# Kernel tuning notes

Measured on AMD Instinct MI355X. Metric: run time of the kernel, lower is better.

The kernel has to match this reference:

```python
import jax, jax.numpy as jnp
from jax import lax
import numpy as np

D_MODEL = 1024
BATCH = 8
SEQ = 4096
DEPTH = 2

HEAD_DIM = 64
ROPE_THETA = 500000.0
PARTIAL_ROT = HEAD_DIM // 4
NORM_EPS = 1e-6
Q_BLOCK = 128

NSA_HEADS = 8
NSA_GROUPS = 2
NSA_REP = NSA_HEADS // NSA_GROUPS
CMP_LEN = 32
CMP_STRIDE = 16
CMP_HID = 4 * HEAD_DIM
SLC_LEN = 64
SLC_TOPK = 16
WIN = 512
NSA_Q_BLOCK = 32

FOX_HEADS = 8

MLA_HEADS = 8
MLA_Q_LORA = 384
MLA_KV_LORA = 256
MLA_NOPE = 64
MLA_ROPE = 32
MLA_V = 64

D_FF = 2816
CONV_W = 3

NSA_W = NSA_HEADS * HEAD_DIM
NSA_KV_W = NSA_GROUPS * HEAD_DIM
FOX_W = FOX_HEADS * HEAD_DIM
MLA_W = MLA_HEADS * MLA_V

IN_SIZES = (
    NSA_W,
    6 * NSA_KV_W,
    3 * NSA_HEADS,
    3 * FOX_W,
    FOX_HEADS,
    MLA_Q_LORA,
    MLA_KV_LORA,
    MLA_ROPE,
    3 * D_MODEL,
)
N_IN = NSA_W + 6 * NSA_KV_W + 3 * NSA_HEADS + 3 * FOX_W + FOX_HEADS + MLA_Q_LORA + MLA_KV_LORA + MLA_ROPE + 3 * D_MODEL


def rms_norm(x, g):
    xf = x.astype(jnp.float32)
    y = xf * lax.rsqrt(jnp.mean(xf * xf, axis=-1, keepdims=True) + NORM_EPS)
    return (y * g.astype(jnp.float32)).astype(x.dtype)


def rotary(x, positions, rot_dim):
    half = rot_dim // 2
    inv_freq = ROPE_THETA ** (-jnp.arange(half, dtype=jnp.float32) / half)
    ang = positions.astype(jnp.float32)[..., None] * inv_freq
    ang = ang.reshape(ang.shape[:2] + (1,) * (x.ndim - 3) + (half,))
    cos, sin = jnp.cos(ang), jnp.sin(ang)
    xr = x[..., :rot_dim].astype(jnp.float32)
    x1, x2 = xr[..., :half], xr[..., half:]
    rot = jnp.concatenate([x1 * cos - x2 * sin, x2 * cos + x1 * sin], axis=-1).astype(x.dtype)
    return jnp.concatenate([rot, x[..., rot_dim:]], axis=-1)


def masked_softmax(s, mask):
    s = jnp.where(mask, s.astype(jnp.float32), -jnp.inf)
    m = jnp.max(s, axis=-1, keepdims=True)
    m = jnp.where(jnp.isfinite(m), m, 0.0)
    p = jnp.exp(s - m)
    return p / jnp.maximum(jnp.sum(p, axis=-1, keepdims=True), 1e-30)


def causal_attention_blocked(q, k, v, scale, log_decay=None):
    B, S, H, _ = q.shape
    dv = v.shape[-1]
    k_pos = jnp.arange(S)
    F = None if log_decay is None else jnp.transpose(log_decay, (0, 2, 1))

    def block(i):
        t0 = i * Q_BLOCK
        qb = lax.dynamic_slice_in_dim(q, t0, Q_BLOCK, axis=1)
        s = jnp.einsum('bqhd,bshd->bhqs', qb, k).astype(jnp.float32) * scale
        if F is not None:
            fq = lax.dynamic_slice_in_dim(F, t0, Q_BLOCK, axis=2)
            s = s + fq[..., None] - F[:, :, None, :]
        q_pos = t0 + jnp.arange(Q_BLOCK)
        p = masked_softmax(s, k_pos[None, :] <= q_pos[:, None])
        return jnp.einsum('bhqs,bshd->bqhd', p.astype(v.dtype), v)

    out = lax.map(block, jnp.arange(S // Q_BLOCK))
    return jnp.moveaxis(out, 0, 1).reshape(B, S, H, dv)


def nsa_mixer(q, kv, gate_logits, positions, pe_k, w1_k, w2_k, pe_v, w1_v, w2_v):
    B, S, _ = q.shape
    G, R, Dh = NSA_GROUPS, NSA_REP, HEAD_DIM
    scale = Dh ** -0.5
    q = q.reshape(B, S, G, R, Dh)
    k_cmp, v_cmp, k_slc, v_slc, k_win, v_win = [t.reshape(B, S, G, Dh) for t in jnp.split(kv, 6, axis=-1)]

    n_cmp = (S - CMP_LEN) // CMP_STRIDE + 1
    blk_idx = CMP_STRIDE * np.arange(n_cmp)[:, None] + np.arange(CMP_LEN)[None, :]

    def compress(t, pe, w1, w2):
        blocks = t[:, blk_idx] + pe[:, None, :]
        blocks = jnp.transpose(blocks, (0, 1, 3, 2, 4)).reshape(B, n_cmp, G, CMP_LEN * Dh)
        return jax.nn.gelu(blocks @ w1) @ w2

    kc = compress(k_cmp, pe_k, w1_k, w2_k)
    vc = compress(v_cmp, pe_v, w1_v, w2_v)
    t_np = np.arange(S)
    cmp_end = CMP_STRIDE * np.arange(n_cmp) + CMP_LEN - 1
    s_cmp = jnp.einsum('bsgrd,bngd->bgrsn', q, kc).astype(jnp.float32) * scale
    p_cmp = masked_softmax(s_cmp, cmp_end[None, :] <= t_np[:, None])
    o_cmp = jnp.einsum('bgrsn,bngd->bsgrd', p_cmp.astype(vc.dtype), vc)

    n_slc = S // SLC_LEN
    c0 = CMP_STRIDE * np.arange(n_cmp)[:, None]
    s0 = SLC_LEN * np.arange(n_slc)[None, :]
    overlap = np.clip(np.minimum(c0 + CMP_LEN, s0 + SLC_LEN) - np.maximum(c0, s0), 0, None) / CMP_LEN
    imp = jnp.einsum('bgrsn,nj->bgsj', p_cmp, jnp.asarray(overlap, jnp.float32))
    cur = t_np // SLC_LEN
    j = np.arange(n_slc)
    forced = (j[None, :] == 0) | (j[None, :] == cur[:, None]) | (j[None, :] == cur[:, None] - 1)
    future = j[None, :] > cur[:, None]
    imp = jnp.where(forced, 1e9, jnp.where(future, -1e9, imp))
    n_top = min(SLC_TOPK, n_slc)
    _, sel = lax.top_k(imp, n_top)

    q_r = rotary(q, positions, PARTIAL_ROT)
    k_slc = rotary(k_slc, positions, PARTIAL_ROT)
    k_win = rotary(k_win, positions, PARTIAL_ROT)
    k_slc_b = jnp.transpose(k_slc.reshape(B, n_slc, SLC_LEN, G, Dh), (0, 3, 1, 2, 4))
    v_slc_b = jnp.transpose(v_slc.reshape(B, n_slc, SLC_LEN, G, Dh), (0, 3, 1, 2, 4))
    pad = ((0, 0), (WIN, 0), (0, 0), (0, 0))
    k_win_p = jnp.pad(k_win, pad)
    v_win_p = jnp.pad(v_win, pad)
    b_ix = jnp.arange(B)[:, None, None, None]
    g_ix = jnp.arange(G)[None, :, None, None]
    QB = NSA_Q_BLOCK

    def block(i):
        t0 = i * QB
        qb = lax.dynamic_slice_in_dim(q_r, t0, QB, axis=1)
        tq = t0 + jnp.arange(QB)
        idx = lax.dynamic_slice_in_dim(sel, t0, QB, axis=2)
        kg = k_slc_b[b_ix, g_ix, idx]
        vg = v_slc_b[b_ix, g_ix, idx]
        s = jnp.einsum('bqgrd,bgqnld->bgrqnl', qb, kg).astype(jnp.float32) * scale
        s_pos = idx[..., None] * SLC_LEN + jnp.arange(SLC_LEN)
        m_sel = (s_pos <= tq[None, None, :, None, None]).reshape(B, G, 1, QB, n_top * SLC_LEN)
        p = masked_softmax(s.reshape(B, G, R, QB, n_top * SLC_LEN), m_sel)
        o_s = jnp.einsum('bgrqk,bgqkd->bqgrd', p.astype(vg.dtype), vg.reshape(B, G, QB, n_top * SLC_LEN, Dh))
        kw = lax.dynamic_slice_in_dim(k_win_p, t0, QB + WIN, axis=1)
        vw = lax.dynamic_slice_in_dim(v_win_p, t0, QB + WIN, axis=1)
        s_w = jnp.einsum('bqgrd,bkgd->bgrqk', qb, kw).astype(jnp.float32) * scale
        kpos = t0 - WIN + jnp.arange(QB + WIN)
        diff = tq[:, None] - kpos[None, :]
        m_win = (kpos[None, :] >= 0) & (diff >= 0) & (diff < WIN)
        p_w = masked_softmax(s_w, m_win)
        o_w = jnp.einsum('bgrqk,bkgd->bqgrd', p_w.astype(vw.dtype), vw)
        return o_s, o_w

    o_slc, o_win = lax.map(block, jnp.arange(S // QB))
    o_slc = jnp.moveaxis(o_slc, 0, 1).reshape(B, S, G, R, Dh)
    o_win = jnp.moveaxis(o_win, 0, 1).reshape(B, S, G, R, Dh)
    g = jax.nn.sigmoid(gate_logits.astype(jnp.float32)).astype(q.dtype).reshape(B, S, G, R, 3)
    o = g[..., 0:1] * o_cmp + g[..., 1:2] * o_slc + g[..., 2:3] * o_win
    return o.reshape(B, S, NSA_W)


def fox_mixer(qkv, f_logits, b_forget):
    B, S, _ = qkv.shape
    q, k, v = [t.reshape(B, S, FOX_HEADS, HEAD_DIM) for t in jnp.split(qkv, 3, axis=-1)]
    log_f = jax.nn.log_sigmoid(f_logits.astype(jnp.float32) + b_forget.astype(jnp.float32))
    F = jnp.cumsum(log_f, axis=1)
    o = causal_attention_blocked(q, k, v, HEAD_DIM ** -0.5, F)
    return o.reshape(B, S, FOX_W)


def mla_mixer(c_q, c_kv, k_rope, positions, q_norm, w_uq, kv_norm, w_ukv):
    B, S, _ = c_q.shape
    H = MLA_HEADS
    q = (rms_norm(c_q, q_norm) @ w_uq).reshape(B, S, H, MLA_NOPE + MLA_ROPE)
    kv = (rms_norm(c_kv, kv_norm) @ w_ukv).reshape(B, S, H, MLA_NOPE + MLA_V)
    q_nope, q_pe = q[..., :MLA_NOPE], rotary(q[..., MLA_NOPE:], positions, MLA_ROPE)
    k_nope, v = kv[..., :MLA_NOPE], kv[..., MLA_NOPE:]
    k_pe = rotary(k_rope, positions, MLA_ROPE)
    qf = jnp.concatenate([q_nope, q_pe], axis=-1)
    kf = jnp.concatenate([k_nope, jnp.broadcast_to(k_pe[:, :, None, :], (B, S, H, MLA_ROPE))], axis=-1)
    o = causal_attention_blocked(qf, kf, v, (MLA_NOPE + MLA_ROPE) ** -0.5)
    return o.reshape(B, S, MLA_W)


def hybrid_mixer(x, positions, norm, w_in, b_forget, pe_k, w1_k, w2_k, pe_v, w1_v, w2_v,
                 q_norm, w_uq, kv_norm, w_ukv, w_br_nsa, w_br_fox, w_br_mla, w_out):
    B, S, D = x.shape
    h = rms_norm(x, norm)
    proj = h @ w_in
    (nsa_q, nsa_kv, nsa_g, fox_qkv, fox_f, mla_cq, mla_ckv, mla_kr, merge_g) = jnp.split(
        proj, np.cumsum(IN_SIZES)[:-1].tolist(), axis=-1)
    o_nsa = nsa_mixer(nsa_q, nsa_kv, nsa_g, positions, pe_k, w1_k, w2_k, pe_v, w1_v, w2_v)
    o_fox = fox_mixer(fox_qkv, fox_f, b_forget)
    o_mla = mla_mixer(mla_cq, mla_ckv, mla_kr, positions, q_norm, w_uq, kv_norm, w_ukv)
    gates = jax.nn.sigmoid(merge_g.astype(jnp.float32)).astype(x.dtype).reshape(B, S, 3, D)
    merged = (gates[:, :, 0] * (o_nsa @ w_br_nsa)
              + gates[:, :, 1] * (o_fox @ w_br_fox)
              + gates[:, :, 2] * (o_mla @ w_br_mla))
    return merged @ w_out


def conv_ffn(x, norm, w_up, conv_w, conv_b, w_down):
    S = x.shape[1]
    h = rms_norm(x, norm)
    u, v = jnp.split(h @ w_up, 2, axis=-1)
    up = jnp.pad(u, ((0, 0), (CONV_W - 1, 0), (0, 0)))
    uc = sum(conv_w[k] * up[:, k:k + S] for k in range(CONV_W)) + conv_b
    return (jax.nn.silu(uc) * v) @ w_down


def setup_inputs(seed: int = 0) -> dict:
    key = jax.random.key(seed)
    ks = jax.random.split(key, 32)
    f32 = jnp.float32
    L = DEPTH

    def nrm(i, shape, scale):
        return jax.random.normal(ks[i], shape, f32) * scale

    x = nrm(0, (BATCH, SEQ, D_MODEL), 1.0)
    positions = (jax.random.randint(ks[1], (BATCH, 1), 0, 1024, dtype=jnp.int32)
                 + jnp.arange(SEQ, dtype=jnp.int32)[None, :])
    return {
        "x": x,
        "positions": positions,
        "mix_norm": 1.0 + nrm(2, (L, D_MODEL), 0.02),
        "w_in": nrm(3, (L, D_MODEL, N_IN), D_MODEL ** -0.5),
        "b_forget": jax.random.uniform(ks[4], (L, FOX_HEADS), f32, 2.0, 6.0),
        "cmp_pe_k": nrm(5, (L, CMP_LEN, HEAD_DIM), 0.1),
# ... rest of the reference not shown
```

## Files before the change

kernel.hip:

```cpp
#include <hip/hip_runtime.h>
#include <hip/hip_cooperative_groups.h>
#include <stdint.h>
#include <stdio.h>
#include <type_traits>
namespace cg = cooperative_groups;

#ifndef ONE_LAUNCH
#define ONE_LAUNCH 1

#endif

#define DI __device__ __forceinline__
typedef unsigned short bf16_t;
typedef short bf16x8 __attribute__((ext_vector_type(8)));
typedef float f32x4 __attribute__((ext_vector_type(4)));
typedef float f32x16 __attribute__((ext_vector_type(16)));
typedef float f32x2 __attribute__((ext_vector_type(2)));
typedef __bf16 bfx2 __attribute__((ext_vector_type(2)));
typedef unsigned u32x4 __attribute__((ext_vector_type(4)));
typedef unsigned u32x2 __attribute__((ext_vector_type(2)));
typedef unsigned long long u64;

constexpr int T_ = 32768, S_ = 4096, NB_ = 8, D_ = 1024, DFF_ = 2816, NIN_ = 6592;
constexpr float EPS_ = 1e-6f;
// ... 290 lines not shown
    const int idx = it * 64 + lane, r = idx / CPR, c = idx % CPR;
    __builtin_nontemporal_store(*(const u32x4*)(stg + r * LD + c * 8), (u32x4*)(dst + (size_t)r * ld + c * 8));
  }
}
template <bool SWAP> DI void inproj_tile(const Params& p, int layer, int tm, int tn, bf16_t* smem) {
  const bf16_t* wl = (const bf16_t*)(p.ws + O_W) + (size_t)layer * W_LAYER;
  f32x4 acc[8][4]; zero_acc<8, 4>(acc);
  RowPtr ap{(const bf16_t*)(p.ws + O_XG) + (size_t)tm * 256 * D_, (size_t)D_}, bp{wl + W_IN + (size_t)tn * 256 * D_, (size_t)D_};
  gemm_main<8, 4, SWAP>(acc, ap, 64, bp, 64, 16, smem);
  const int lane = TIDX() & 63, wid = TIDX() >> 6, wm = wid >> 2, wn = wid & 3, l15 = lane & 15, quad = lane >> 4;
  const float* ssq = (const float*)(p.ws + O_SSQ);
  bf16_t* stg = smem + wid * STG_WAVE;
  const int trow0 = tm * 256 + wm * 128;
  if constexpr (!SWAP) {
    bf16_t* dst; int hh, hd;
    if (tn == 4) { dst = (bf16_t*)(p.ws + (wn < 2 ? O_VSLCT : O_VWINT)); hh = 2; hd = wn & 1; } else { dst = (bf16_t*)(p.ws + O_FOXVT); hh = 8; hd = (tn - 9) * 4 + wn; }
    constexpr int VLD = 136;
#pragma unroll
    for (int i = 0; i < 8; ++i) {
      const int t0 = trow0 + i * 16 + quad * 4;
      float rs[4];
#pragma unroll
      for (int r = 0; r < 4; ++r) rs[r] = rstd_from16(ssq + (size_t)(t0 + r) * 16, 1.f / 1024.f);
#pragma unroll
      for (int j = 0; j < 4; ++j)
        *(u32x2*)(stg + (j * 16 + l15) * VLD + i * 16 + quad * 4) = (u32x2){pk2(acc[i][j][0] * rs[0], acc[i][j][1] * rs[1]), pk2(acc[i][j][2] * rs[2], acc[i][j][3] * rs[3])};
    }
    const int b = trow0 >> 12, s0 = trow0 & 4095;
    stage_out<64, 128, VLD>(stg, dst + ((size_t)(b * hh + hd) * 64) * S_ + s0, (size_t)S_, lane);
  } else {
    const int slab = tn * 4 + wn;
    if (slab == 54) {
#pragma unroll
      for (int i = 0; i < 8; ++i) {
        const int t = trow0 + i * 16 + l15; const float rs = rstd_from16(ssq + (size_t)t * 16, 1.f / 1024.f);
        float* gt = (float*)(p.ws + O_GATES) + (size_t)t * 24; float* lf = (float*)(p.ws + O_LOGF) + (size_t)t * 8;
#pragma unroll
        for (int r = 0; r < 4; ++r) gt[quad * 4 + r] = sigmoidf_(acc[i][0][r] * rs);
        if (quad < 2) {
#pragma unroll
          for (int r = 0; r < 4; ++r) gt[16 + quad * 4 + r] = sigmoidf_(acc[i][1][r] * rs);
        } else {
#pragma unroll
          for (int r = 0; r < 4; ++r) { const int h = (quad - 2) * 4 + r; const float xx = acc[i][1][r] * rs + p.b_forget[layer * 8 + h]; lf[h] = fminf(xx, 0.f) - log1pf(__expf(-fabsf(xx))); }
        }
        const float* rp = (const float*)(p.ws + O_ROPE16) + (size_t)t * 32 + quad * 8; float o1[4], o2[4];
#pragma unroll
        for (int r = 0; r < 4; ++r) { const float cs = rp[2 * r], sn = rp[2 * r + 1], x1 = acc[i][2][r] * rs, x2 = acc[i][3][r] * rs; o1[r] = x1 * cs - x2 * sn; o2[r] = x2 * cs + x1 * sn; }
        bf16_t* kp = (bf16_t*)(p.ws + O_MLAKPE) + (size_t)t * 32 + quad * 4;
        *(u32x2*)kp = (u32x2){pk2(o1[0], o1[1]), pk2(o1[2], o1[3])}; *(u32x2*)(kp + 16) = (u32x2){pk2(o2[0], o2[1]), pk2(o2[2], o2[3])};
      }
    } else if (slab != 55) {
      bf16_t* dbuf; int dld, dcol, kind = 0; float qs = 1.f; int cslot = 0;
      if (slab < 8) { dbuf = (bf16_t*)(p.ws + O_NSAQ); dld = 512; dcol = slab * 64; qs = QS64_; }
      else if (slab < 12) { dbuf = (bf16_t*)(p.ws + O_KVCMP); dld = 256; dcol = (slab - 8) * 64; }
      else if (slab < 16) { dbuf = (bf16_t*)(p.ws + (slab < 14 ? O_KSLC : O_KWIN)); dld = 128; dcol = (slab & 1) * 64; kind = 1; }
      else if (slab < 28) { dbuf = (bf16_t*)(p.ws + O_FOXQ); dld = 512; dcol = (slab - 20) * 64; qs = QS64_; }
      else if (slab < 36) { dbuf = (bf16_t*)(p.ws + O_FOXK); dld = 512; dcol = (slab - 28) * 64; }
      else if (slab < 50) { dbuf = (bf16_t*)(p.ws + O_CQ); dld = 384; dcol = (slab - 44) * 64; kind = 2; cslot = slab - 44; }
      else { dbuf = (bf16_t*)(p.ws + O_CKV); dld = 256; dcol = (slab - 50) * 64; kind = 2; cslot = 8 + slab - 50; }
#pragma unroll
      for (int i = 0; i < 8; ++i) {
        const int row = i * 16 + l15, t = trow0 + row; const float rs = rstd_from16(ssq + (size_t)t * 16, 1.f / 1024.f) * qs;
        if (kind == 1) {
          const float* rp = (const float*)(p.ws + O_ROPE8) + (size_t)t * 16 + (quad & 1) * 8;
          f32x4 v, o;
#pragma unroll
          for (int r = 0; r < 4; ++r) { v[r] = acc[i][0][r] * rs; o[r] = __shfl_xor(v[r], 32); }
#pragma unroll
          for (int r = 0; r < 4; ++r) { const float cs = rp[2 * r], sn = rp[2 * r + 1]; v[r] = quad < 2 ? v[r] * cs - o[r] * sn : v[r] * cs + o[r] * sn; }
          stage4(stg, row, quad * 4, v, 1.f);
        } else stage4(stg, row, quad * 4, acc[i][0], rs);
#pragma unroll
        for (int j = 1; j < 4; ++j) stage4(stg, row, j * 16 + quad * 4, acc[i][j], rs);
        if (kind == 2) {
          float s = 0.f;
#pragma unroll
          for (int j = 0; j < 4; ++j) { const f32x4 a = acc[i][j] * rs; s += a[0] * a[0] + a[1] * a[1] + a[2] * a[2] + a[3] * a[3]; }
          s += __shfl_xor(s, 16); s += __shfl_xor(s, 32);
          if (quad == 0) ((float*)(p.ws + O_CSSQ))[(size_t)t * 16 + cslot] = s;
        }
      }
      stage_out<128, 64, STG_LD>(stg, dbuf + (size_t)trow0 * dld + dcol, (size_t)dld, lane);
    }
  }
  __syncthreads();
}
DI void phase_inproj(const Params& p, int layer, unsigned char* smem) {
  xcd_tiles(16, 14, [&](int tm, int tn) {
    const bool vt = (tn == 4 || tn == 9 || tn == 10);
    if (vt) inproj_tile<false>(p, layer, tm, tn, (bf16_t*)smem); else inproj_tile<true>(p, layer, tm, tn, (bf16_t*)smem);
  });
}

template <int KIND> DI void mlaup_tile(const Params& p, int layer, int tm, int tn, bf16_t* smem) {
  const bf16_t* wl = (const bf16_t*)(p.ws + O_W) + (size_t)layer * W_LAYER;
  f32x4 acc[8][4]; zero_acc<8, 4>(acc);
  constexpr int K = KIND == 0 ? 384 : 256;
  RowPtr ap{KIND == 0 ? (const bf16_t*)(p.ws + O_CQ) + (size_t)tm * 256 * 384 : (const bf16_t*)(p.ws + O_CKV) + (size_t)tm * 256 * 256, (size_t)K};
  RowPtr bp{KIND == 0 ? wl + W_UQ + (size_t)tn * 256 * 384 : wl + W_UKV + (size_t)(tn - 3) * 256 * 256, (size_t)K};
  gemm_main<8, 4, KIND != 2>(acc, ap, 64, bp, 64, K / 64, smem);
  const int lane = TIDX() & 63, wid = TIDX() >> 6, wm = wid >> 2, wn = wid & 3, l15 = lane & 15, quad = lane >> 4;
  const float* cssq = (const float*)(p.ws + O_CSSQ);
  bf16_t* stg = smem + wid * STG_WAVE; const int trow0 = tm * 256 + wm * 128;
  if constexpr (KIND == 2) {
    bf16_t* dst = (bf16_t*)(p.ws + O_MLAVT); const int h = (tn - 5) * 4 + wn;
    constexpr int VLD = 136;
#pragma unroll
    for (int i = 0; i < 8; ++i) {
      asm volatile("" ::: "memory");
      const int t0 = trow0 + i * 16 + quad * 4; float rs[4];
#pragma unroll
      for (int r = 0; r < 4; ++r) { const float* c = cssq + (size_t)(t0 + r) * 16 + 8; rs[r] = rsqrtf((c[0] + c[1] + c[2] + c[3]) * (1.f / 256.f) + EPS_); }
#pragma unroll
      for (int j = 0; j < 4; ++j)
        *(u32x2*)(stg + (j * 16 + l15) * VLD + i * 16 + quad * 4) = (u32x2){pk2(acc[i][j][0] * rs[0], acc[i][j][1] * rs[1]), pk2(acc[i][j][2] * rs[2], acc[i][j][3] * rs[3])};
    }
    stage_out<64, 128, VLD>(stg, dst + ((size_t)((trow0 >> 12) * 8 + h) * 64) * S_ + (trow0 & 4095), (size_t)S_, lane);
  } else if constexpr (KIND == 1) {
#pragma unroll
    for (int i = 0; i < 8; ++i) {
      asm volatile("" ::: "memory");
      const int row = i * 16 + l15, t = trow0 + row; const float* c = cssq + (size_t)t * 16;
      const float rs = rsqrtf((c[8] + c[9] + c[10] + c[11]) * (1.f / 256.f) + EPS_);
#pragma unroll
      for (int j = 0; j < 4; ++j) stage4(stg, row, j * 16 + quad * 4, acc[i][j], rs);
    }
    stage_out<128, 64, STG_LD>(stg, (bf16_t*)(p.ws + O_MLAKN) + (size_t)trow0 * 512 + (tn - 3) * 256 + wn * 64, (size_t)512, lane);
  } else {
    const int n0 = tn * 256 + wn * 64, ph = n0 % 96;
#pragma unroll
    for (int i = 0; i < 8; ++i) {
      asm volatile("" ::: "memory");
      const int row = i * 16 + l15, t = trow0 + row; const float* c = cssq + (size_t)t * 16;
      const float rs = rsqrtf((c[0] + c[1] + c[2] + c[3] + c[4] + c[5]) * (1.f / 384.f) + EPS_) * QS96_;
      f32x4 v0 = acc[i][0] * rs, v1 = acc[i][1] * rs, v2 = acc[i][2] * rs, v3 = acc[i][3] * rs;
      if (ph != 0) {
        const float* rp = (const float*)(p.ws + O_ROPE16) + (size_t)t * 32 + quad * 8;
        const f32x4 x1 = ph == 64 ? v0 : v2, x2 = ph == 64 ? v1 : v3; f32x4 o1, o2;
#pragma unroll
        for (int r = 0; r < 4; ++r) { const float cs = rp[2 * r], sn = rp[2 * r + 1]; o1[r] = x1[r] * cs - x2[r] * sn; o2[r] = x2[r] * cs + x1[r] * sn; }
        if (ph == 64) { v0 = o1; v1 = o2; } else { v2 = o1; v3 = o2; }
      }
      stage4(stg, row, quad * 4, v0, 1.f); stage4(stg, row, 16 + quad * 4, v1, 1.f); stage4(stg, row, 32 + quad * 4, v2, 1.f); stage4(stg, row, 48 + quad * 4, v3, 1.f);
    }
    stage_out<128, 64, STG_LD>(stg, (bf16_t*)(p.ws + O_MLAQ) + (size_t)trow0 * 768 + n0, (size_t)768, lane);
  }
  __syncthreads();
}
struct CmpRowPtr { const bf16_t* base; int r0;
  DI unsigned operator()(int r) const { int R = r0 + r; if (R >= 4080) R = 0; const int b = R / 510, rem = R - b * 510, n = rem >> 1, g = rem & 1; return (unsigned)(b * S_ + 16 * n) * 256u + g * 64; }
  DI bool ok(int r) const { return r0 + r < 4080; } };
DI void compress_item(const Params& p, int layer, int item, bf16_t* smem) {
  const int kv = item >> 4, tm = item & 15;
  const bf16_t* wl = (const bf16_t*)(p.ws + O_W) + (size_t)layer * W_LAYER;
  f32x4 acc[8][4]; zero_acc<8, 4>(acc);
  CmpRowPtr ap{(const bf16_t*)(p.ws + O_KVCMP) + kv * 128, tm * 256};
  RowPtr bp{wl + (kv ? W_1V : W_1K), (size_t)2048};
  gemm_main<8, 4, true>(acc, ap, 256, bp, 64, 32, smem);
  const int lane = TIDX() & 63, wid = TIDX() >> 6, wm = wid >> 2, wn = wid & 3, l15 = lane & 15, quad = lane >> 4;
  constexpr int LDH = 264; bf16_t* H = smem;
  const float* b1 = (const float*)(p.ws + O_BIAS1) + (size_t)(layer * 2 + kv) * 16 * 256;
#pragma unroll
  for (int j = 0; j < 4; ++j) {
    asm volatile("" ::: "memory");
    f32x4 bv = {0.f, 0.f, 0.f, 0.f};
    for (int pc = 0; pc < 16; ++pc) bv += *(const f32x4*)(b1 + pc * 256 + wn * 64 + j * 16 + quad * 4);
#pragma unroll
    for (int i = 0; i < 8; ++i) {
      const int row = wm * 128 + i * 16 + l15, col = wn * 64 + j * 16 + quad * 4;
      *(u32x2*)(H + row * LDH + col) = (u32x2){pk2(gelu_tanh(acc[i][j][0] + bv[0]), gelu_tanh(acc[i][j][1] + bv[1])), pk2(gelu_tanh(acc[i][j][2] + bv[2]), gelu_tanh(acc[i][j][3] + bv[3]))};
    }
  }
  __syncthreads();
  f32x4 a2[2][4];
#pragma unroll
  for (int i = 0; i < 2; ++i)
#pragma unroll
    for (int j = 0; j < 4; ++j) a2[i][j] = (f32x4){0.f, 0.f, 0.f, 0.f};
  const bf16_t* w2 = wl + (kv ? W_2V : W_2K);
#pragma unroll
  for (int ks = 0; ks < 8; ++ks) {
    bf16x8 a[2], b[4];
#pragma unroll
    for (int i = 0; i < 2; ++i) a[i] = *(const bf16x8*)(H + (wid * 32 + i * 16 + l15) * LDH + ks * 32 + quad * 8);
#pragma unroll
    for (int j = 0; j < 4; ++j) b[j] = *(const bf16x8*)(w2 + (size_t)(j * 16 + l15) * 256 + ks * 32 + quad * 8);
#pragma unroll
    for (int i = 0; i < 2; ++i)
#pragma unroll
      for (int j = 0; j < 4; ++j) a2[i][j] = mfma16(a[i], b[j], a2[i][j]);
  }
  bf16_t* kc = (bf16_t*)(p.ws + O_KC); bf16_t* vct = (bf16_t*)(p.ws + O_VCT);
#pragma unroll
  for (int i = 0; i < 2; ++i)
#pragma unroll
    for (int r = 0; r < 4; ++r) {
      const int R = tm * 256 + wid * 32 + i * 16 + quad * 4 + r;
      if (R < 4080) {
        const int b = R / 510, rem = R - b * 510, n = rem >> 1, g = rem & 1;
#pragma unroll
        for (int j = 0; j < 4; ++j) {
          const int d = j * 16 + l15; const bf16_t v = f2bf(a2[i][j][r]);
          if (kv == 0) kc[((size_t)(b * 2 + g) * 256 + n) * 64 + d] = v; else vct[((size_t)(b * 2 + g) * 64 + d) * 256 + n] = v;
        }
      }
    }
  __syncthreads();
}
DI void foxscan_item(const Params& p, int item, float* lds) {
  const int b = item >> 3, h = item & 7, tid = TIDX();
  const float* lf = (const float*)(p.ws + O_LOGF) + (size_t)b * S_ * 8 + h; float v[8]; float s = 0.f;
#pragma unroll
  for (int i = 0; i < 8; ++i) { s += lf[(size_t)(tid * 8 + i) * 8]; v[i] = s; }
  lds[tid] = s; __syncthreads();
  float off = 0.f;
  for (int i = 0; i < tid; ++i) off += lds[i];
  float* F2 = (float*)(p.ws + O_F2) + (size_t)(b * 8 + h) * S_ + tid * 8;
#pragma unroll
  for (int i = 0; i < 8; ++i) F2[i] = -(off + v[i]) * LOG2E_;
  __syncthreads();
}
DI void phase_b(const Params& p, int layer, unsigned char* smem) {
  for (int it = blockIdx.x; it < 96; it += gridDim.x) {
    if (it < 32) compress_item(p, layer, it, (bf16_t*)smem);
    else foxscan_item(p, it - 32, (float*)smem);
  }
  xcd_tiles(16, 7, [&](int tm, int tn) {
    if (tn >= 5) mlaup_tile<2>(p, layer, tm, tn, (bf16_t*)smem); else if (tn >= 3) mlaup_tile<1>(p, layer, tm, tn, (bf16_t*)smem); else mlaup_tile<0>(p, layer, tm, tn, (bf16_t*)smem);
  });
}

constexpr int KC_LD = 72, VC_LD = 264;
DI void cmp_item(const Params& p, int item, unsigned char* smem_) {
  const int b = item >> 6, g = (item >> 5) & 1, tt = item & 31, t0 = tt * 128;
  const int tid = TIDX(), lane = tid & 63, wid = tid >> 6, l15 = lane & 15, quad = lane >> 4;
  bf16_t* kcs = (bf16_t*)smem_;
  bf16_t* vcs = kcs + 256 * KC_LD;
  float* imps = (float*)smem_;
  const int nmax = (t0 + 96) >> 4;
  const int nsub = (nmax >> 4) + 1;
  {
    const bf16_t* kcg = (const bf16_t*)(p.ws + O_KC) + (size_t)(b * 2 + g) * 256 * 64; const bf16_t* vcg = (const bf16_t*)(p.ws + O_VCT) + (size_t)(b * 2 + g) * 64 * 256;
    const int nrows = ((nsub + 1) & ~1) * 16;
    for (int e = tid; e < nrows * 8; e += NTHR) {
      const int n = e >> 3, dc = (e & 7) * 8;
      *(u32x4*)(kcs + n * KC_LD + dc) = n < 255 ? *(const u32x4*)(kcg + (size_t)n * 64 + dc) : (u32x4){0u, 0u, 0u, 0u};
    }
    const int ncs = nrows >> 3;
    for (int e = tid; e < 64 * ncs; e += NTHR) {
      const int d = e / ncs, nc = (e - d * ncs) * 8;
      u32x4 v = *(const u32x4*)(vcg + (size_t)d * 256 + nc);
      if (nc + 8 > 255) v[3] &= 0x0000ffffu;
      *(u32x4*)(vcs + d * VC_LD + nc) = v;
    }
  }
  __syncthreads();
  const int tq = t0 + wid * 16 + l15;
  const size_t trow = (size_t)b * S_ + tq;
  float impa[16], p3a[16];
#pragma unroll
  for (int s = 0; s < 16; ++s) { impa[s] = 0.f; p3a[s] = 0.f; }
  const float* gts = (const float*)(p.ws + O_GATES) + trow * 24;
#pragma unroll 1
  for (int r4 = 0; r4 < 4; ++r4) {
    const int head = g * 4 + r4;
    const bf16_t* qp = (const bf16_t*)(p.ws + O_NSAQ) + trow * 512 + head * 64 + quad * 8;
    const bf16x8 q0 = *(const bf16x8*)qp, q1 = *(const bf16x8*)(qp + 32);
    auto score = [&](int s) -> f32x4 {
      const bf16_t* kr = kcs + (s * 16 + l15) * KC_LD + quad * 8;
      f32x4 a = {0.f, 0.f, 0.f, 0.f};
      a = mfma16(*(const bf16x8*)kr, q0, a); a = mfma16(*(const bf16x8*)(kr + 32), q1, a);
#pragma unroll
      for (int r = 0; r < 4; ++r) { const int n = s * 16 + quad * 4 + r; a[r] = (16 * n + 31 <= tq) ? a[r] : -INFINITY; }
      return a;
    };
    float mx = -INFINITY;
#pragma unroll 1
    for (int s = 0; s < nsub; ++s) { const f32x4 a = score(s); mx = fmaxf(mx, fmaxf(fmaxf(a[0], a[1]), fmaxf(a[2], a[3]))); }
    mx = fmaxf(mx, __shfl_xor(mx, 16)); mx = fmaxf(mx, __shfl_xor(mx, 32));
    if (mx == -INFINITY) mx = 0.f;
    float sum = 0.f;
#pragma unroll 1
    for (int s = 0; s < nsub; ++s) { const f32x4 a = score(s); sum += (ex2(a[0] - mx) + ex2(a[1] - mx)) + (ex2(a[2] - mx) + ex2(a[3] - mx)); }
    sum += __shfl_xor(sum, 16); sum += __shfl_xor(sum, 32);
    const float inv = 1.f / fmaxf(sum, 1e-30f);
    f32x4 oacc[4];
#pragma unroll
    for (int j = 0; j < 4; ++j) oacc[j] = (f32x4){0.f, 0.f, 0.f, 0.f};
#pragma unroll
    for (int c = 0; c < 8; ++c) {
      asm volatile("" ::: "memory");
      if (2 * c < nsub) {
        f32x4 pa = score(2 * c), pb = {-INFINITY, -INFINITY, -INFINITY, -INFINITY};
        if (2 * c + 1 < nsub) pb = score(2 * c + 1);
#pragma unroll
        for (int r = 0; r < 4; ++r) { pa[r] = ex2(pa[r] - mx) * inv; pb[r] = ex2(pb[r] - mx) * inv; }
        impa[2 * c] += pa[0] + pa[1] + pa[2] + 0.5f * pa[3]; p3a[2 * c] += pa[3];
        impa[2 * c + 1] += pb[0] + pb[1] + pb[2] + 0.5f * pb[3]; p3a[2 * c + 1] += pb[3];
        const u32x4 pw = {pk2(pa[0], pa[1]), pk2(pa[2], pa[3]), pk2(pb[0], pb[1]), pk2(pb[2], pb[3])};
        const bf16x8 pf = __builtin_bit_cast(bf16x8, pw);
#pragma unroll
        for (int j = 0; j < 4; ++j) {
          const bf16_t* vr = vcs + (j * 16 + l15) * VC_LD + c * 32 + quad * 4;
          const u32x2 lo = *(const u32x2*)vr, hi = *(const u32x2*)(vr + 16);
          const u32x4 vw = {lo[0], lo[1], hi[0], hi[1]};
          oacc[j] = mfma16(__builtin_bit_cast(bf16x8, vw), pf, oacc[j]);
        }
      }
    }
    const float g0 = gts[head * 3 + 0];
    bf16_t* op = (bf16_t*)(p.ws + O_ONSA) + trow * 512 + head * 64 + quad * 4;
#pragma unroll
    for (int j = 0; j < 4; ++j) store4(op + j * 16, oacc[j], g0);
  }
  __syncthreads();
  float* myimp = imps + wid * 1024 + l15 * 64;
  const int cur = tq >> 6;
#pragma unroll
  for (int s = 0; s < 16; ++s) {
    const float up = __shfl(p3a[s], (lane + 48) & 63);
    const float up0 = s ? __shfl(p3a[s ? s - 1 : 0], (lane + 48) & 63) : 0.f;
    const float prev = quad ? up : up0;
    float v = impa[s] + 0.5f * prev;
    const int j = 4 * s + quad;
    if (j == 0 || j == cur || j == cur - 1) v = 1e9f; else if (j > cur) v = -1e9f;
    myimp[j] = v;
  }
  __syncthreads();
  u64* sel = (u64*)(p.ws + O_SEL) + (size_t)(b * 2 + g) * S_ + t0 + wid * 16;
#pragma unroll 1
  for (int q = 0; q < 16; ++q) {
    const float mine = imps[wid * 1024 + q * 64 + lane]; int rank = 0;
#pragma unroll
    for (int i = 0; i < 64; ++i) { const float v = __uint_as_float(__builtin_amdgcn_readlane(__float_as_uint(mine), i)); rank += (v > mine || (v == mine && i < lane)) ? 1 : 0; }
    const u64 m = __ballot(rank < 16);
    if (lane == 0) sel[q] = m;
  }
  __syncthreads();
}
constexpr int PC_ITEMS = NB_ * 2 * 32;
DI void phase_c(const Params& p, unsigned char* smem) { for (int it = blockIdx.x; it < PC_ITEMS; it += gridDim.x) cmp_item(p, it, smem); }

enum { M_FOX = 0, M_MLA = 1, M_WIN = 2, M_SLC = 3 };
template <int MODE> struct ACfg { static constexpr int DQK = MODE == M_MLA ? 96 : 64, KLD = DQK + 8, NKC = DQK / 8 * 64, KCH = (NKC + NTHR - 1) / NTHR, K_ELEMS = 64 * KLD, V_ELEMS = 64 * 72, STAGE = K_ELEMS + V_ELEMS + 128; };
struct AState { f32x16 o[2]; f32x16 mr; float m, l; };

template <int MODE>
DI void flash_pass(AState& st, const bf16x8* qf, u64 tmask, u64 wmask,
                   const bf16_t* kbase, size_t kld, const bf16_t* kpe, const bf16_t* vtbase, const float* fbias,
                   int tq, u64 mysel, bf16_t* smem) {
  typedef ACfg<MODE> C;
  typedef std::integral_constant<int, 0> S0; typedef std::integral_constant<int, 1> S1;
  const int tid = TIDX(), lane = tid & 63, l31 = lane & 31, half = lane >> 5;
  u32x4 rk[2][C::KCH], rv[2]; float rf[2] = {0.f, 0.f};
  auto gload = [&](int j, auto setc) {
    constexpr int S = decltype(setc)::value;
    const int k0 = j * 64;
#pragma unroll
    for (int i = 0; i < C::KCH; ++i) {
      const int c0 = tid + NTHR * i, c = c0 < C::NKC ? c0 : C::NKC - 1;
      if constexpr (MODE == M_MLA) {
        const int key = c / 12, dc = c % 12;
        const bf16_t* src = dc < 8 ? kbase + (size_t)(k0 + key) * kld + dc * 8 : kpe + (size_t)(k0 + key) * 32 + (dc - 8) * 8;
        rk[S][i] = *(const u32x4*)src;
      } else { const int key = c >> 3, dc = c & 7; rk[S][i] = *(const u32x4*)(kbase + (size_t)(k0 + key) * kld + dc * 8); }
    }
    { const int d = tid >> 3, kc = tid & 7; rv[S] = *(const u32x4*)(vtbase + (size_t)d * S_ + k0 + kc * 8); }
    if constexpr (MODE == M_FOX) rf[S] = fbias[k0 + (tid & 63)];
  };
  auto sstore = [&](int stg, auto setc) {
    constexpr int S = decltype(setc)::value;
    bf16_t* Ks = smem + stg * C::STAGE; bf16_t* Vs = Ks + C::K_ELEMS;
#pragma unroll
    for (int i = 0; i < C::KCH; ++i) {
      const int c = tid + NTHR * i;
      if (c < C::NKC) {
        if constexpr (MODE == M_MLA) { const int key = c / 12, dc = c % 12; *(u32x4*)(Ks + key * C::KLD + dc * 8) = rk[S][i]; }
        else { const int key = c >> 3, dc = c & 7; *(u32x4*)(Ks + key * C::KLD + dc * 8) = rk[S][i]; }
      }
    }
    {
      const int d = tid >> 3, kc = tid & 7, cgp = kc >> 1, a = kc & 1;
      bf16_t* dst = Vs + d * 72 + cgp * 16 + 4 * a;
      *(u32x2*)dst = (u32x2){rv[S][0], rv[S][1]}; *(u32x2*)(dst + 8) = (u32x2){rv[S][2], rv[S][3]};
    }
    if constexpr (MODE == M_FOX) { if (tid < 64) ((float*)(Vs + C::V_ELEMS))[tid] = rf[S]; }
  };
  const int tmin = __builtin_amdgcn_readfirstlane(tq - l31), tmax = tmin + 31;
  auto compute = [&](int j, int stg) {
    bool active = (wmask >> j) & 1;
    if constexpr (MODE == M_SLC) active = active && __any((mysel >> j) & 1);
    if (active) {
      const bf16_t* Ks = smem + stg * C::STAGE; const bf16_t* Vs = Ks + C::K_ELEMS;
      f32x16 s0 = st.mr, s1 = st.mr;
      const bf16_t* kr = Ks + l31 * C::KLD + half * 8;
#pragma unroll
      for (int ks = 0; ks < C::DQK / 16; ++ks) {
        s0 = mfma32(*(const bf16x8*)(kr + ks * 16), qf[ks], s0);
        s1 = mfma32(*(const bf16x8*)(kr + 32 * C::KLD + ks * 16), qf[ks], s1);
      }
      const int k0 = j * 64;
      if constexpr (MODE == M_FOX) {
        const float* fb = (const float*)(Vs + C::V_ELEMS) + 4 * half;
#pragma unroll
        for (int g4 = 0; g4 < 4; ++g4) {
          const f32x4 b0 = *(const f32x4*)(fb + 8 * g4), b1 = *(const f32x4*)(fb + 32 + 8 * g4);
#pragma unroll
          for (int r = 0; r < 4; ++r) { s0[4 * g4 + r] += b0[r]; s1[4 * g4 + r] += b1[r]; }
        }
      }
      bool need = k0 + 63 > tmin;
      if constexpr (MODE == M_WIN) need = need || (k0 <= tmax - 512);
      if constexpr (MODE == M_SLC) {
        if (!need) {
          const bool rsel = ((mysel >> j) & 1) != 0;
          if (!__all(rsel)) {
#pragma unroll
            for (int r = 0; r < 16; ++r) { s0[r] = rsel ? s0[r] : -INFINITY; s1[r] = rsel ? s1[r] : -INFINITY; }
          }
        }
      }
      if (need) {
        const bool rowok = MODE == M_SLC ? ((mysel >> j) & 1) != 0 : true;
#pragma unroll
        for (int r = 0; r < 16; ++r) {
          const int key = k0 + (r & 3) + 8 * (r >> 2) + 4 * half;
          bool ok0 = rowok && key <= tq, ok1 = rowok && key + 32 <= tq;
          if constexpr (MODE == M_WIN) { ok0 = ok0 && (tq - key < 512); ok1 = ok1 && (tq - key - 32 < 512); }
          s0[r] = ok0 ? s0[r] : -INFINITY; s1[r] = ok1 ? s1[r] : -INFINITY;
        }
      }
      int im = (int)0x80000000;
#pragma unroll
      for (int r = 0; r < 16; ++r) im = max(im, max(__float_as_int(s0[r]), __float_as_int(s1[r])));
      im = max(im, __shfl_xor(im, 32));
      constexpr int TBITS = 0x41200000;
      if (__any(im > TBITS)) {
        const float d = im > TBITS ? __int_as_float(im) : 0.f;
        const float a = ex2(-d);
#pragma unroll
        for (int r = 0; r < 16; ++r) { s0[r] -= d; s1[r] -= d; st.o[0][r] *= a; st.o[1][r] *= a; }
        st.l *= a; st.m += d;
#pragma unroll
        for (int r = 0; r < 16; ++r) st.mr[r] = -st.m;
      }
      float sum = 0.f;
#pragma unroll
      for (int r = 0; r < 16; ++r) { s0[r] = ex2(s0[r]); s1[r] = ex2(s1[r]); sum += s0[r] + s1[r]; }
      st.l += sum;
      const bf16_t* vr = Vs + l31 * 72 + half * 8;
#pragma unroll
      for (int c = 0; c < 4; ++c) {
        u32x4 pw;
        if (c < 2) pw = (u32x4){pk2(s0[8 * c + 0], s0[8 * c + 1]), pk2(s0[8 * c + 2], s0[8 * c + 3]), pk2(s0[8 * c + 4], s0[8 * c + 5]), pk2(s0[8 * c + 6], s0[8 * c + 7])};
        else pw = (u32x4){pk2(s1[8 * (c - 2) + 0], s1[8 * (c - 2) + 1]), pk2(s1[8 * (c - 2) + 2], s1[8 * (c - 2) + 3]), pk2(s1[8 * (c - 2) + 4], s1[8 * (c - 2) + 5]), pk2(s1[8 * (c - 2) + 6], s1[8 * (c - 2) + 7])};
        const bf16x8 pf = __builtin_bit_cast(bf16x8, pw);
        st.o[0] = mfma32(*(const bf16x8*)(vr + c * 16), pf, st.o[0]);
        st.o[1] = mfma32(*(const bf16x8*)(vr + 32 * 72 + c * 16), pf, st.o[1]);
      }
    }
  };
  u64 tm = tmask;
  if (tm == 0) return;
  auto pop = [&]() -> int { if (!tm) return -1; const int j = __builtin_ctzll(tm); tm &= tm - 1; return j; };
  int t0 = pop(), t1 = pop(), t2 = pop(), t3 = pop();
  gload(t0, S0{}); gload(t1 >= 0 ? t1 : t0, S1{});
  sstore(0, S0{}); sstore(1, S1{});
  gload(t2 >= 0 ? t2 : t0, S0{}); gload(t3 >= 0 ? t3 : t0, S1{});
  __syncthreads();
  int stg = 0;
  auto step = [&](auto setc) -> bool {
    const int t4 = pop();
    sstore(stg == 0 ? 2 : stg - 1, setc);
    gload(t4 >= 0 ? t4 : t0, setc);
    __builtin_amdgcn_sched_barrier(0);
    compute(t0, stg);
    __syncthreads();
    if (t1 < 0) return true;
    t0 = t1; t1 = t2; t2 = t3; t3 = t4; stg = stg == 2 ? 0 : stg + 1;
    return false;
  };
  for (;;) {
    if (step(S0{})) break;
    if (step(S1{})) break;
  }
}
DI void astate_init(AState& s) {
#pragma unroll
  for (int r = 0; r < 16; ++r) { s.o[0][r] = 0.f; s.o[1][r] = 0.f; }
#pragma unroll
  for (int r = 0; r < 16; ++r) s.mr[r] = 0.f;
  s.m = 0.f; s.l = 0.f;
}
DI u64 lowbits(int n) { return n >= 64 ? ~0ull : ((1ull << n) - 1ull); }

template <int MODE> DI void dense_attn_item(const Params& p, int b, int h, int qt, bf16_t* smem) {
  const int lane = TIDX() & 63, wid = TIDX() >> 6, l31 = lane & 31, half = lane >> 5;
  const int t0 = qt * 256, tq = t0 + wid * 32 + l31; const size_t trow = (size_t)b * S_ + tq;
  constexpr int NQ = ACfg<MODE>::DQK / 16;
  bf16x8 qf[NQ];
  const bf16_t* qp = MODE == M_FOX ? (const bf16_t*)(p.ws + O_FOXQ) + trow * 512 + h * 64 : (const bf16_t*)(p.ws + O_MLAQ) + trow * 768 + h * 96;
#pragma unroll
  for (int ks = 0; ks < NQ; ++ks) qf[ks] = *(const bf16x8*)(qp + ks * 16 + half * 8);
  AState st; astate_init(st);
  const u64 tmask = lowbits(4 * qt + 4), wmask = lowbits(((t0 + wid * 32 + 31) >> 6) + 1);
  if constexpr (MODE == M_FOX)
    flash_pass<M_FOX>(st, qf, tmask, wmask, (const bf16_t*)(p.ws + O_FOXK) + (size_t)b * S_ * 512 + h * 64, 512, nullptr,
                      (const bf16_t*)(p.ws + O_FOXVT) + (size_t)(b * 8 + h) * 64 * S_, (const float*)(p.ws + O_F2) + (size_t)(b * 8 + h) * S_, tq, 0ull, smem);
  else
    flash_pass<M_MLA>(st, qf, tmask, wmask, (const bf16_t*)(p.ws + O_MLAKN) + (size_t)b * S_ * 512 + h * 64, 512, (const bf16_t*)(p.ws + O_MLAKPE) + (size_t)b * S_ * 32,
                      (const bf16_t*)(p.ws + O_MLAVT) + (size_t)(b * 8 + h) * 64 * S_, nullptr, tq, 0ull, smem);
  const float l = st.l + __shfl_xor(st.l, 32), inv = 1.f / fmaxf(l, 1e-30f);
  bf16_t* op = (bf16_t*)qp;
#pragma unroll
  for (int dt = 0; dt < 2; ++dt)
#pragma unroll
    for (int g4 = 0; g4 < 4; ++g4) {
      const int d = dt * 32 + g4 * 8 + half * 4;
      *(u32x2*)(op + d) = (u32x2){pk2(st.o[dt][4 * g4] * inv, st.o[dt][4 * g4 + 1] * inv), pk2(st.o[dt][4 * g4 + 2] * inv, st.o[dt][4 * g4 + 3] * inv)};
    }
}
DI void nsa_attn_item(const Params& p, int b, int g, int qt, bf16_t* smem) {
  const int lane = TIDX() & 63, wid = TIDX() >> 6, l31 = lane & 31, half = lane >> 5;
  const int t0 = qt * 64, tw0 = t0 + (wid >> 2) * 32, tq = tw0 + l31, head = g * 4 + (wid & 3); const size_t trow = (size_t)b * S_ + tq;
  bf16x8 qf[4];
  const bf16_t* qp = (const bf16_t*)(p.ws + O_NSAQ) + trow * 512 + head * 64;
#pragma unroll
  for (int ks = 0; ks < 4; ++ks) qf[ks] = *(const bf16x8*)(qp + ks * 16 + half * 8);
  {
    const float* rp = (const float*)(p.ws + O_ROPE8) + trow * 16;
    u32x4 me = __builtin_bit_cast(u32x4, qf[0]), ot;
#pragma unroll
    for (int e = 0; e < 4; ++e) ot[e] = __shfl_xor(me[e], 32);
    unsigned res[4];
#pragma unroll
    for (int e = 0; e < 4; ++e) {
      float o2[2];
#pragma unroll
      for (int u = 0; u < 2; ++u) {
        const int f = 2 * e + u; const float cs = rp[2 * f], sn = rp[2 * f + 1];
        const float a = bf2f((bf16_t)(u ? me[e] >> 16 : me[e] & 0xffffu)), o = bf2f((bf16_t)(u ? ot[e] >> 16 : ot[e] & 0xffffu));
        o2[u] = half == 0 ? a * cs - o * sn : a * cs + o * sn;
      }
      res[e] = pk2(o2[0], o2[1]);
    }
    qf[0] = __builtin_bit_cast(bf16x8, (u32x4){res[0], res[1], res[2], res[3]});
  }
  const float* gts = (const float*)(p.ws + O_GATES) + trow * 24 + head * 3;
  const int cur = t0 >> 6;
  f32x16 res[2];
  {
    AState st; astate_init(st);
    const int first = t0 >= 511 ? (t0 - 511) >> 6 : 0, firstw = tw0 >= 511 ? (tw0 - 511) >> 6 : 0;
    const u64 tmask = lowbits(cur + 1) & ~lowbits(first), wmask = lowbits(cur + 1) & ~lowbits(firstw);
    flash_pass<M_WIN>(st, qf, tmask, wmask, (const bf16_t*)(p.ws + O_KWIN) + (size_t)b * S_ * 128 + g * 64, 128, nullptr,
                      (const bf16_t*)(p.ws + O_VWINT) + (size_t)(b * 2 + g) * 64 * S_, nullptr, tq, 0ull, smem);
    const float l = st.l + __shfl_xor(st.l, 32), sc = gts[2] / fmaxf(l, 1e-30f);
#pragma unroll
    for (int r = 0; r < 16; ++r) { res[0][r] = st.o[0][r] * sc; res[1][r] = st.o[1][r] * sc; }
  }
  {
    AState st; astate_init(st);
    const u64* selp = (const u64*)(p.ws + O_SEL) + (size_t)(b * 2 + g) * S_;
    const u64 mysel = selp[tq];
    const u64 m64 = selp[t0 + lane];
    unsigned lo = (unsigned)m64, hi = (unsigned)(m64 >> 32);
#pragma unroll
    for (int o = 32; o >= 1; o >>= 1) { lo |= __shfl_xor(lo, o); hi |= __shfl_xor(hi, o); }
    const u64 um = (((u64)(unsigned)__builtin_amdgcn_readfirstlane(hi) << 32) | (u64)(unsigned)__builtin_amdgcn_readfirstlane(lo)) & lowbits(cur + 1);
    flash_pass<M_SLC>(st, qf, um, um, (const bf16_t*)(p.ws + O_KSLC) + (size_t)b * S_ * 128 + g * 64, 128, nullptr,
                      (const bf16_t*)(p.ws + O_VSLCT) + (size_t)(b * 2 + g) * 64 * S_, nullptr, tq, mysel, smem);
    const float l = st.l + __shfl_xor(st.l, 32), sc = gts[1] / fmaxf(l, 1e-30f);
#pragma unroll
    for (int r = 0; r < 16; ++r) { res[0][r] += st.o[0][r] * sc; res[1][r] += st.o[1][r] * sc; }
  }
  bf16_t* op = (bf16_t*)(p.ws + O_ONSA) + trow * 512 + head * 64;
#pragma unroll
  for (int dt = 0; dt < 2; ++dt)
#pragma unroll
    for (int g4 = 0; g4 < 4; ++g4) {
      const int d = dt * 32 + g4 * 8 + half * 4;
      const u32x2 oc = *(const u32x2*)(op + d);
      const float c0 = bf2f((bf16_t)(oc[0] & 0xffffu)), c1 = bf2f((bf16_t)(oc[0] >> 16)), c2 = bf2f((bf16_t)(oc[1] & 0xffffu)), c3 = bf2f((bf16_t)(oc[1] >> 16));
      *(u32x2*)(op + d) = (u32x2){pk2(res[dt][4 * g4] + c0, res[dt][4 * g4 + 1] + c1), pk2(res[dt][4 * g4 + 2] + c2, res[dt][4 * g4 + 3] + c3)};
    }
}
constexpr int PD_ITEMS = 16 * 192;
DI void phase_d(const Params& p, unsigned char* smem) {
  for (int it = blockIdx.x; it < PD_ITEMS; it += gridDim.x) {
    const int r = it / 192, w = it % 192, qt = 15 - r;
    if (w < 64) dense_attn_item<M_MLA>(p, w >> 3, w & 7, qt, (bf16_t*)smem);
    else if (w < 128) dense_attn_item<M_FOX>(p, (w - 64) >> 3, (w - 64) & 7, qt, (bf16_t*)smem);
    else { const int i = w - 128, bg = i & 15, q4 = i >> 4; nsa_attn_item(p, bg >> 1, bg & 1, qt * 4 + q4, (bf16_t*)smem); }
  }
}

DI void merge_tile(const Params& p, int layer, int tm, int tn, bf16_t* smem) {
  typedef GemmLds<8, 2> L;
  const bf16_t* wl = (const bf16_t*)(p.ws + O_W) + (size_t)layer * W_LAYER;
  const int tid = TIDX(), lane = tid & 63, wid = tid >> 6, wm = wid >> 2, wn = wid & 3, l15 = lane & 15, quad = lane >> 4;
  f32x4 mg[8][2]; zero_acc<8, 2>(mg);
// ... 340 lines not shown
```

Before: 6.016 ms.

## Split compression work finer, dedicate blocks per phase_b task, speculate exp2

The MLP compression items are halved in row size (128 instead of 256 rows), giving 64 items. Each of the first 64 blocks now takes exactly one compression item, while the remaining blocks handle the FoX scan and the MLA up-projection tiles with an explicit per-XCD slot assignment. The goal is to run compression concurrently with the other phase_b work instead of serialising everything over one item loop. Separately, the sparse-attention softmax computes exp2 speculatively before the rare max-rescale branch and recomputes only when rescaling occurs. The scheduling assumes the grid is larger than 64 blocks and a multiple of 8, and any block with blockIdx.x < 64 returns early from phase_b.

```diff
diff --git a/kernel.hip b/kernel.hip
--- a/kernel.hip
+++ b/kernel.hip
@@ -466,12 +466,12 @@
   DI unsigned operator()(int r) const { int R = r0 + r; if (R >= 4080) R = 0; const int b = R / 510, rem = R - b * 510, n = rem >> 1, g = rem & 1; return (unsigned)(b * S_ + 16 * n) * 256u + g * 64; }
   DI bool ok(int r) const { return r0 + r < 4080; } };
 DI void compress_item(const Params& p, int layer, int item, bf16_t* smem) {
-  const int kv = item >> 4, tm = item & 15;
+  const int kv = item >> 5, tm = item & 31;
   const bf16_t* wl = (const bf16_t*)(p.ws + O_W) + (size_t)layer * W_LAYER;
-  f32x4 acc[8][4]; zero_acc<8, 4>(acc);
-  CmpRowPtr ap{(const bf16_t*)(p.ws + O_KVCMP) + kv * 128, tm * 256};
+  f32x4 acc[4][4]; zero_acc<4, 4>(acc);
+  CmpRowPtr ap{(const bf16_t*)(p.ws + O_KVCMP) + kv * 128, tm * 128};
   RowPtr bp{wl + (kv ? W_1V : W_1K), (size_t)2048};
-  gemm_main<8, 4, true>(acc, ap, 256, bp, 64, 32, smem);
+  gemm_main<4, 4, true>(acc, ap, 256, bp, 64, 32, smem);
   const int lane = TIDX() & 63, wid = TIDX() >> 6, wm = wid >> 2, wn = wid & 3, l15 = lane & 15, quad = lane >> 4;
   constexpr int LDH = 264; bf16_t* H = smem;
   const float* b1 = (const float*)(p.ws + O_BIAS1) + (size_t)(layer * 2 + kv) * 16 * 256;
@@ -481,45 +481,35 @@
     f32x4 bv = {0.f, 0.f, 0.f, 0.f};
     for (int pc = 0; pc < 16; ++pc) bv += *(const f32x4*)(b1 + pc * 256 + wn * 64 + j * 16 + quad * 4);
 #pragma unroll
-    for (int i = 0; i < 8; ++i) {
-      const int row = wm * 128 + i * 16 + l15, col = wn * 64 + j * 16 + quad * 4;
+    for (int i = 0; i < 4; ++i) {
+      const int row = wm * 64 + i * 16 + l15, col = wn * 64 + j * 16 + quad * 4;
       *(u32x2*)(H + row * LDH + col) = (u32x2){pk2(gelu_tanh(acc[i][j][0] + bv[0]), gelu_tanh(acc[i][j][1] + bv[1])), pk2(gelu_tanh(acc[i][j][2] + bv[2]), gelu_tanh(acc[i][j][3] + bv[3]))};
     }
   }
   __syncthreads();
-  f32x4 a2[2][4];
-#pragma unroll
-  for (int i = 0; i < 2; ++i)
-#pragma unroll
-    for (int j = 0; j < 4; ++j) a2[i][j] = (f32x4){0.f, 0.f, 0.f, 0.f};
+  f32x4 a2[4];
+#pragma unroll
+  for (int j = 0; j < 4; ++j) a2[j] = (f32x4){0.f, 0.f, 0.f, 0.f};
   const bf16_t* w2 = wl + (kv ? W_2V : W_2K);
 #pragma unroll
   for (int ks = 0; ks < 8; ++ks) {
-    bf16x8 a[2], b[4];
-#pragma unroll
-    for (int i = 0; i < 2; ++i) a[i] = *(const bf16x8*)(H + (wid * 32 + i * 16 + l15) * LDH + ks * 32 + quad * 8);
-#pragma unroll
-    for (int j = 0; j < 4; ++j) b[j] = *(const bf16x8*)(w2 + (size_t)(j * 16 + l15) * 256 + ks * 32 + quad * 8);
-#pragma unroll
-    for (int i = 0; i < 2; ++i)
-#pragma unroll
-      for (int j = 0; j < 4; ++j) a2[i][j] = mfma16(a[i], b[j], a2[i][j]);
+    const bf16x8 a = *(const bf16x8*)(H + (wid * 16 + l15) * LDH + ks * 32 + quad * 8);
+#pragma unroll
+    for (int j = 0; j < 4; ++j) a2[j] = mfma16(a, *(const bf16x8*)(w2 + (size_t)(j * 16 + l15) * 256 + ks * 32 + quad * 8), a2[j]);
   }
   bf16_t* kc = (bf16_t*)(p.ws + O_KC); bf16_t* vct = (bf16_t*)(p.ws + O_VCT);
 #pragma unroll
-  for (int i = 0; i < 2; ++i)
-#pragma unroll
-    for (int r = 0; r < 4; ++r) {
-      const int R = tm * 256 + wid * 32 + i * 16 + quad * 4 + r;
-      if (R < 4080) {
-        const int b = R / 510, rem = R - b * 510, n = rem >> 1, g = rem & 1;
-#pragma unroll
-        for (int j = 0; j < 4; ++j) {
-          const int d = j * 16 + l15; const bf16_t v = f2bf(a2[i][j][r]);
-          if (kv == 0) kc[((size_t)(b * 2 + g) * 256 + n) * 64 + d] = v; else vct[((size_t)(b * 2 + g) * 64 + d) * 256 + n] = v;
-        }
-      }
-    }
+  for (int r = 0; r < 4; ++r) {
+    const int R = tm * 128 + wid * 16 + quad * 4 + r;
+    if (R < 4080) {
+      const int b = R / 510, rem = R - b * 510, n = rem >> 1, g = rem & 1;
+#pragma unroll
+      for (int j = 0; j < 4; ++j) {
+        const int d = j * 16 + l15; const bf16_t v = f2bf(a2[j][r]);
+        if (kv == 0) kc[((size_t)(b * 2 + g) * 256 + n) * 64 + d] = v; else vct[((size_t)(b * 2 + g) * 64 + d) * 256 + n] = v;
+      }
+    }
+  }
   __syncthreads();
 }
 DI void foxscan_item(const Params& p, int item, float* lds) {
@@ -536,13 +526,15 @@
   __syncthreads();
 }
 DI void phase_b(const Params& p, int layer, unsigned char* smem) {
-  for (int it = blockIdx.x; it < 96; it += gridDim.x) {
-    if (it < 32) compress_item(p, layer, it, (bf16_t*)smem);
-    else foxscan_item(p, it - 32, (float*)smem);
-  }
-  xcd_tiles(16, 7, [&](int tm, int tn) {
-    if (tn >= 5) mlaup_tile<2>(p, layer, tm, tn, (bf16_t*)smem); else if (tn >= 3) mlaup_tile<1>(p, layer, tm, tn, (bf16_t*)smem); else mlaup_tile<0>(p, layer, tm, tn, (bf16_t*)smem);
-  });
+  if (blockIdx.x < 64) { compress_item(p, layer, blockIdx.x, (bf16_t*)smem); return; }
+  for (int it = blockIdx.x - 64; it < 64; it += gridDim.x - 64) foxscan_item(p, it, (float*)smem);
+  {
+    const int xcd = blockIdx.x & 7, slot = (blockIdx.x >> 3) - 8, nslots = (gridDim.x >> 3) - 8;
+    for (int li = slot; li < 16 * 7; li += nslots) {
+      const int mg = li / 56, rem = li - mg * 56, tn = rem >> 3, tm = xcd * 16 + mg * 8 + (rem & 7);
+      if (tn >= 5) mlaup_tile<2>(p, layer, tm, tn, (bf16_t*)smem); else if (tn >= 3) mlaup_tile<1>(p, layer, tm, tn, (bf16_t*)smem); else mlaup_tile<0>(p, layer, tm, tn, (bf16_t*)smem);
+    }
+  }
 }
 
 constexpr int KC_LD = 72, VC_LD = 264;
@@ -750,18 +742,21 @@
       for (int r = 0; r < 16; ++r) im = max(im, max(__float_as_int(s0[r]), __float_as_int(s1[r])));
       im = max(im, __shfl_xor(im, 32));
       constexpr int TBITS = 0x41200000;
+      f32x16 e0, e1;
+#pragma unroll
+      for (int r = 0; r < 16; ++r) { e0[r] = ex2(s0[r]); e1[r] = ex2(s1[r]); }
       if (__any(im > TBITS)) {
         const float d = im > TBITS ? __int_as_float(im) : 0.f;
         const float a = ex2(-d);
 #pragma unroll
-        for (int r = 0; r < 16; ++r) { s0[r] -= d; s1[r] -= d; st.o[0][r] *= a; st.o[1][r] *= a; }
+        for (int r = 0; r < 16; ++r) { e0[r] = ex2(s0[r] - d); e1[r] = ex2(s1[r] - d); st.o[0][r] *= a; st.o[1][r] *= a; }
         st.l *= a; st.m += d;
 #pragma unroll
         for (int r = 0; r < 16; ++r) st.mr[r] = -st.m;
       }
       float sum = 0.f;
 #pragma unroll
-      for (int r = 0; r < 16; ++r) { s0[r] = ex2(s0[r]); s1[r] = ex2(s1[r]); sum += s0[r] + s1[r]; }
+      for (int r = 0; r < 16; ++r) { s0[r] = e0[r]; s1[r] = e1[r]; sum += e0[r] + e1[r]; }
       st.l += sum;
       const bf16_t* vr = Vs + l31 * 72 + half * 8;
 #pragma unroll
```

Result: no change. 5.927 ms (-1.5%).
